# Performance work log

Hardware: AMD Instinct MI355X
Metric: run time of the kernel (lower is better)

## Reference

```python
"""Hybrid decoder block with parallel head groups: an S5 diagonal state-space group and a gated DeltaNet group.

Inputs:
  x : (BATCH, SEQ, D_MODEL) float32 residual stream
  p : (DEPTH, BATCH, SEQ, PLE_DIM) float32 per-layer input embeddings
  plus all learned parameters (stacked over DEPTH).
Output:
  (BATCH, SEQ, D_MODEL) float32, after the final RMSNorm.

Per layer: h += W_out [S5(u_s) * silu(z_s) ; GDN(q,k,v) * silu(z_d)] with all branch inputs taken
from one combined input projection of RMSNorm(h); then h += sigmoid(h W_g) * RMSNorm(p[i] W_p).
"""
import math
import jax, jax.numpy as jnp
from jax import lax

D_MODEL = 1024
BATCH = 16
SEQ = 2048
DEPTH = 1

D_MIX = D_MODEL
D_SSM = D_MIX // 2
D_DN = D_MIX - D_SSM
SSM_GROUP = 16
SSM_GROUPS = D_SSM // SSM_GROUP
SSM_STATE = 64
DN_HEAD_DIM = 128
DN_HEADS = D_DN // DN_HEAD_DIM
DN_CONV = 4
DN_CHUNK = 64
PLE_DIM = 256
NORM_EPS = 1e-6

SPLIT_1 = D_SSM
SPLIT_2 = SPLIT_1 + D_SSM
SPLIT_3 = SPLIT_2 + D_DN
SPLIT_4 = SPLIT_3 + D_DN
SPLIT_5 = SPLIT_4 + D_DN
SPLIT_6 = SPLIT_5 + D_DN
SPLIT_7 = SPLIT_6 + DN_HEADS
D_IN_PROJ = SPLIT_7 + DN_HEADS


def rms_norm(x, g):
    xf = x.astype(jnp.float32)
    y = xf * lax.rsqrt(jnp.mean(xf * xf, axis=-1, keepdims=True) + NORM_EPS)
    return (y * g.astype(jnp.float32)).astype(x.dtype)


def l2_normalize(x):
    return x * lax.rsqrt(jnp.sum(x * x, axis=-1, keepdims=True) + NORM_EPS)


def _complex_linear_combine(earlier, later):
    a1r, a1i, b1r, b1i = earlier
    a2r, a2i, b2r, b2i = later
    ar = a2r * a1r - a2i * a1i
    ai = a2r * a1i + a2i * a1r
    br = a2r * b1r - a2i * b1i + b2r
    bi = a2r * b1i + a2i * b1r + b2i
    return (ar, ai, br, bi)


def s5_branch(u, A_re, A_im, B_re, B_im, C_re, C_im, D, log_dt, w_glu, b_glu):
    """S5 MIMO diagonal SSM per group of 16 channels, ZOH discretisation, then GELU + GLU.
    u: (B, L, D_SSM) -> (B, L, D_SSM) float32"""
    f32 = jnp.float32
    bsz, L, _ = u.shape
    uf = u.astype(f32)
    ug = uf.reshape(bsz, L, SSM_GROUPS, SSM_GROUP)
    dt = jnp.exp(log_dt.astype(f32))[:, None]
    lr = A_re.astype(f32)
    li = A_im.astype(f32)
    mag = jnp.exp(lr * dt)
    ang = li * dt
    ab_r = mag * jnp.cos(ang)
    ab_i = mag * jnp.sin(ang)
    den = lr * lr + li * li
    nr = ab_r - 1.0
    ni = ab_i
    cr = (nr * lr + ni * li) / den
    ci = (ni * lr - nr * li) / den
    Br = B_re.astype(f32)
    Bi = B_im.astype(f32)
    bb_r = cr[..., None] * Br - ci[..., None] * Bi
    bb_i = cr[..., None] * Bi + ci[..., None] * Br
    bu_r = jnp.einsum('gph,blgh->blgp', bb_r, ug)
    bu_i = jnp.einsum('gph,blgh->blgp', bb_i, ug)
    a_r = jnp.broadcast_to(ab_r, (1, L) + ab_r.shape)
    a_i = jnp.broadcast_to(ab_i, (1, L) + ab_i.shape)
    _, _, s_r, s_i = lax.associative_scan(_complex_linear_combine, (a_r, a_i, bu_r, bu_i), axis=1)
    y = (jnp.einsum('ghp,blgp->blgh', C_re.astype(f32), s_r)
         - jnp.einsum('ghp,blgp->blgh', C_im.astype(f32), s_i))
    y = y.reshape(bsz, L, D_SSM) + D.astype(f32) * uf
    y = jax.nn.gelu(y)
    y = y * jax.nn.sigmoid(y @ w_glu.astype(f32) + b_glu.astype(f32))
    return y


def causal_depthwise_conv(x, w):
    K, C = w.shape
    return lax.conv_general_dilated(x, w[:, None, :], window_strides=(1,), padding=((K - 1, 0),),
                                    dimension_numbers=('NWC', 'WIO', 'NWC'), feature_group_count=C)


def chunk_gated_delta_rule(q, k, v, g, beta):
    """q,k: (B,L,H,Dk) (q pre-scaled), v: (B,L,H,Dv), g: log decay (B,L,H), beta: (B,L,H).
    Recurrence S_t = exp(g_t) S_{t-1} (I - beta_t k_t k_t^T) + beta_t k_t v_t^T, o_t = S_t^T q_t."""
    f32 = jnp.float32
    bsz, L, H, Dk = q.shape
    Dv = v.shape[-1]
    C = DN_CHUNK
    N = L // C

    def to_chunks(t):
        return t.reshape(bsz, N, C, H, -1).transpose(0, 1, 3, 2, 4)

    q, k, v = to_chunks(q), to_chunks(k), to_chunks(v)
    g = g.reshape(bsz, N, C, H).transpose(0, 1, 3, 2)
    beta = beta.reshape(bsz, N, C, H).transpose(0, 1, 3, 2)
    g = jnp.cumsum(g, axis=-1)
    causal = jnp.tril(jnp.ones((C, C), dtype=bool))
    strict = jnp.tril(jnp.ones((C, C), dtype=bool), k=-1)
    diff = g[..., :, None] - g[..., None, :]
    decay = jnp.where(causal, jnp.exp(jnp.where(causal, diff, 0.0)), 0.0)
    k_beta = k * beta[..., None]
    v_beta = v * beta[..., None]
    lower = jnp.where(strict, jnp.einsum('bnhid,bnhjd->bnhij', k_beta, k) * decay, 0.0)
    tri = lower + jnp.eye(C, dtype=f32)
    rhs = jnp.concatenate([v_beta, k_beta * jnp.exp(g)[..., None]], axis=-1)
    sol = lax.linalg.triangular_solve(tri, rhs, left_side=True, lower=True, unit_diagonal=True)
    u = sol[..., :Dv]
    w = sol[..., Dv:]
    attn_intra = jnp.where(causal, jnp.einsum('bnhid,bnhjd->bnhij', q, k) * decay, 0.0)

    def step(S, inp):
        q_c, k_c, u_c, w_c, g_c, a_c = inp
        v_new = u_c - jnp.einsum('bhck,bhkv->bhcv', w_c, S)
        o = (jnp.einsum('bhck,bhkv->bhcv', q_c * jnp.exp(g_c)[..., None], S)
             + jnp.einsum('bhij,bhjv->bhiv', a_c, v_new))
        g_last = g_c[..., -1]
        k_dec = k_c * jnp.exp(g_last[..., None] - g_c)[..., None]
        S = S * jnp.exp(g_last)[..., None, None] + jnp.einsum('bhck,bhcv->bhkv', k_dec, v_new)
        return S, o

    xs = tuple(jnp.moveaxis(t, 1, 0) for t in (q, k, u, w, g, attn_intra))
    S0 = jnp.zeros((bsz, H, Dk, Dv), dtype=f32)
    _, o = lax.scan(step, S0, xs)
    o = jnp.moveaxis(o, 0, 1).transpose(0, 1, 3, 2, 4).reshape(bsz, L, H, Dv)
    return o


def gated_deltanet_branch(q, k, v, z, b_raw, a_raw, conv_w, A_log, dt_bias, norm_g):
    """Gated DeltaNet head group. q,k,v,z: (B,L,D_DN); b_raw,a_raw: (B,L,DN_HEADS) -> (B,L,D_DN)"""
    f32 = jnp.float32
    bsz, L, _ = q.shape
    qkv = jnp.concatenate([q, k, v], axis=-1).astype(f32)
    qkv = jax.nn.silu(causal_depthwise_conv(qkv, conv_w.astype(f32)))
    q, k, v = jnp.split(qkv, [D_DN, 2 * D_DN], axis=-1)
    q = l2_normalize(q.reshape(bsz, L, DN_HEADS, DN_HEAD_DIM)) * (DN_HEAD_DIM ** -0.5)
    k = l2_normalize(k.reshape(bsz, L, DN_HEADS, DN_HEAD_DIM))
    v = v.reshape(bsz, L, DN_HEADS, DN_HEAD_DIM)
    beta = jax.nn.sigmoid(b_raw.astype(f32))
    g = -jnp.exp(A_log.astype(f32)) * jax.nn.softplus(a_raw.astype(f32) + dt_bias.astype(f32))
    o = chunk_gated_delta_rule(q, k, v, g, beta)
    zf = z.astype(f32).reshape(bsz, L, DN_HEADS, DN_HEAD_DIM)
    o = rms_norm(o, norm_g) * jax.nn.silu(zf)
    return o.reshape(bsz, L, D_DN)


def setup_inputs(seed: int = 0) -> dict:
    key = jax.random.key(seed)
    ks = jax.random.split(key, 24)
    f32 = jnp.float32
    nrm = lambda k, s, sc: jax.random.normal(k, s, f32) * sc
    x = jax.random.normal(ks[0], (BATCH, SEQ, D_MODEL), f32)
    p = jax.random.normal(ks[1], (DEPTH, BATCH, SEQ, PLE_DIM), f32)
    norm_mix_g = 1.0 + nrm(ks[2], (DEPTH, D_MODEL), 0.02)
    w_in = nrm(ks[3], (DEPTH, D_MODEL, D_IN_PROJ), D_MODEL ** -0.5)
    n_idx = jnp.arange(SSM_STATE, dtype=f32)
    ssm_A_re = -0.5 + nrm(ks[4], (DEPTH, SSM_GROUPS, SSM_STATE), 0.01)
    ssm_A_im = math.pi * n_idx + nrm(ks[5], (DEPTH, SSM_GROUPS, SSM_STATE), 0.01)
    ssm_B_re = nrm(ks[6], (DEPTH, SSM_GROUPS, SSM_STATE, SSM_GROUP), (2 * SSM_GROUP) ** -0.5)
    ssm_B_im = nrm(ks[7], (DEPTH, SSM_GROUPS, SSM_STATE, SSM_GROUP), (2 * SSM_GROUP) ** -0.5)
    ssm_C_re = nrm(ks[8], (DEPTH, SSM_GROUPS, SSM_GROUP, SSM_STATE), SSM_STATE ** -0.5)
    ssm_C_im = nrm(ks[9], (DEPTH, SSM_GROUPS, SSM_GROUP, SSM_STATE), SSM_STATE ** -0.5)
    ssm_D = nrm(ks[10], (DEPTH, D_SSM), 1.0)
    ssm_log_dt = jax.random.uniform(ks[11], (DEPTH, SSM_GROUPS), f32, math.log(1e-3), math.log(1e-1))
    ssm_w_glu = nrm(ks[12], (DEPTH, D_SSM, D_SSM), D_SSM ** -0.5)
    ssm_b_glu = nrm(ks[13], (DEPTH, D_SSM), 0.01)
    dn_conv_w = nrm(ks[14], (DEPTH, DN_CONV, 3 * D_DN), DN_CONV ** -0.5)
    dn_A_log = jnp.log(jax.random.uniform(ks[15], (DEPTH, DN_HEADS), f32, 1.0, 16.0))
    dt0 = jnp.exp(jax.random.uniform(ks[16], (DEPTH, DN_HEADS), f32, math.log(1e-3), math.log(1e-1)))
    dn_dt_bias = dt0 + jnp.log(-jnp.expm1(-dt0))
    dn_norm_g = 1.0 + nrm(ks[17], (DEPTH, DN_HEAD_DIM), 0.02)
    w_out = nrm(ks[18], (DEPTH, D_MIX, D_MODEL), D_MIX ** -0.5)
    w_ple_proj = nrm(ks[19], (DEPTH, PLE_DIM, D_MODEL), PLE_DIM ** -0.5)
    ple_norm_g = 1.0 + nrm(ks[20], (DEPTH, D_MODEL), 0.02)
    w_ple_gate = nrm(ks[21], (DEPTH, D_MODEL, D_MODEL), D_MODEL ** -0.5)
    final_norm_g = 1.0 + nrm(ks[22], (D_MODEL,), 0.02)
    return {"x": x, "p": p, "norm_mix_g": norm_mix_g, "w_in": w_in,
            "ssm_A_re": ssm_A_re, "ssm_A_im": ssm_A_im, "ssm_B_re": ssm_B_re, "ssm_B_im": ssm_B_im,
            "ssm_C_re": ssm_C_re, "ssm_C_im": ssm_C_im, "ssm_D": ssm_D, "ssm_log_dt": ssm_log_dt,
            "ssm_w_glu": ssm_w_glu, "ssm_b_glu": ssm_b_glu,
            "dn_conv_w": dn_conv_w, "dn_A_log": dn_A_log, "dn_dt_bias": dn_dt_bias, "dn_norm_g": dn_norm_g,
            "w_out": w_out, "w_ple_proj": w_ple_proj, "ple_norm_g": ple_norm_g, "w_ple_gate": w_ple_gate,
            "final_norm_g": final_norm_g}


def reference(x, p, norm_mix_g, w_in, ssm_A_re, ssm_A_im, ssm_B_re, ssm_B_im, ssm_C_re, ssm_C_im,
              ssm_D, ssm_log_dt, ssm_w_glu, ssm_b_glu, dn_conv_w, dn_A_log, dn_dt_bias, dn_norm_g,
              w_out, w_ple_proj, ple_norm_g, w_ple_gate, final_norm_g):
    h = x
    for i in range(DEPTH):
        a = rms_norm(h, norm_mix_g[i])
        proj = a @ w_in[i]
        u_s, z_s, q, k, v, z_d, b_raw, a_raw = jnp.split(
            proj, [SPLIT_1, SPLIT_2, SPLIT_3, SPLIT_4, SPLIT_5, SPLIT_6, SPLIT_7], axis=-1)
        y_s = s5_branch(u_s, ssm_A_re[i], ssm_A_im[i], ssm_B_re[i], ssm_B_im[i], ssm_C_re[i],
                        ssm_C_im[i], ssm_D[i], ssm_log_dt[i], ssm_w_glu[i], ssm_b_glu[i])
        y_s = y_s * jax.nn.silu(z_s.astype(jnp.float32))
        y_d = gated_deltanet_branch(q, k, v, z_d, b_raw, a_raw, dn_conv_w[i], dn_A_log[i],
                                    dn_dt_bias[i], dn_norm_g[i])
        mix = jnp.concatenate([y_s, y_d], axis=-1).astype(h.dtype) @ w_out[i]
        h = h + mix
        e = rms_norm(p[i] @ w_ple_proj[i], ple_norm_g[i])
        h = h + jax.nn.sigmoid(h @ w_ple_gate[i]) * e
    return rms_norm(h, final_norm_g)
```

## Files before the change

### kernel.hip

```cpp
#include <hip/hip_runtime.h>
#include <hip/hip_cooperative_groups.h>
#include <cstdio>
namespace cg = cooperative_groups;

#ifndef REP0
#define REP0 1
#endif
#ifndef REP1
#define REP1 1
#endif
#ifndef REP2
#define REP2 1
#endif
#ifndef REP3
#define REP3 1
#endif
#ifndef REP4
#define REP4 1
#endif
#ifndef MULTI_LAUNCH
#define MULTI_LAUNCH 0
#endif

typedef _Float16 h16;
// ... 641 lines not shown
    const float sc = sEG[t];
    h16x8 o;
#pragma unroll
    for (int e = 0; e < 4; ++e) { o[e] = (h16)((float)lo[e] * sc); o[4 + e] = (h16)((float)hi[e] * sc); }
    *(h16x8*)(QGPi + t * 128 + ((cpos ^ (t & 15)) << 3)) = o;
  }
#pragma unroll 2
  for (int rr = 0; rr < 4; ++rr) {
    const int idx = tid + 256 * rr, dk = idx >> 3, cpos = idx & 7, k2 = cpos >> 2, q = cpos & 3;
    h16x8 o;
#pragma unroll
    for (int e = 0; e < 8; ++e) {
      const int t = k2 * 32 + (e < 4 ? 4 * q + e : 16 + 4 * q + (e - 4));
      o[e] = (h16)((float)KH[t * 136 + dk] * sEL[t]);
    }
    *(h16x8*)(KDTi + dk * 64 + ((cpos ^ (dk & 7)) << 3)) = o;
  }
  const float Glast = sG[63];
  if (tid == 0) DL[item] = expf(Glast);
  __syncthreads();
}

template <int NB>
__device__ __forceinline__ void glds_copy(const h16* __restrict__ g, unsigned char* l) {
#pragma unroll
  for (int i = 0; i < NB / 4096; ++i) {
    const int off = threadIdx.x * 16 + i * 4096;
    __builtin_amdgcn_global_load_lds((const unsigned*)((const unsigned char*)g + off), (unsigned*)(l + off), 16, 0, 0);
  }
}
#define RAW_BARRIER() do { asm volatile("s_waitcnt lgkmcnt(0)" ::: "memory"); __builtin_amdgcn_s_barrier(); asm volatile("" ::: "memory"); } while (0)

__device__ void gdn_chain(const Params& p, int bh, unsigned char* smem) {
  const int tid = threadIdx.x, w = tid >> 6, lane = tid & 63, fr = lane & 15, fq = lane >> 4;
  const float* DL = (const float*)(p.ws + OFF_DL);
  const h16* WPb = (const h16*)(p.ws + OFF_WP) + (size_t)bh * 32 * 64 * 128;
  const h16* KDTb = (const h16*)(p.ws + OFF_KDT) + (size_t)bh * 32 * 128 * 64;
  h16* UTb = (h16*)(p.ws + OFF_UT) + (size_t)bh * 32 * 128 * 64;
  h16* SFb = (h16*)((unsigned char*)p.out + OUT_OFF_SF) + (size_t)bh * 32 * 128 * 128;
  f32x4 S[8][2];
#pragma unroll
  for (int i = 0; i < 8; ++i) { S[i][0] = f32x4{0.f, 0.f, 0.f, 0.f}; S[i][1] = f32x4{0.f, 0.f, 0.f, 0.f}; }
  h16x4 uR[4][2];
  const int uoff = (w * 32 + fr) * 64 + fq * 4;
  glds_copy<16384>(WPb, smem); glds_copy<16384>(KDTb, smem + 16384);
#pragma unroll
  for (int mt = 0; mt < 4; ++mt)
#pragma unroll
    for (int nt = 0; nt < 2; ++nt) uR[mt][nt] = *(const h16x4*)(UTb + uoff + nt * 1024 + mt * 16);
  float dl = DL[bh * 32];
  asm volatile("s_waitcnt vmcnt(0)" ::: "memory");
  RAW_BARRIER();
  for (int c = 0; c < 32; ++c) {
    const int cn = (c + 1 < 32) ? c + 1 : 31;
    const unsigned char* LW = smem + (c & 1) * 32768;
    const unsigned char* LK = LW + 16384;
    unsigned char* LWn = smem + ((c + 1) & 1) * 32768;
    f32x4 uf[4][2];
#pragma unroll
    for (int mt = 0; mt < 4; ++mt)
#pragma unroll
      for (int nt = 0; nt < 2; ++nt)
#pragma unroll
        for (int r = 0; r < 4; ++r) uf[mt][nt][r] = (float)uR[mt][nt][r];
    const float dlc = dl;
    asm volatile("" ::: "memory");
    h16x8 sfr[4][2];
#pragma unroll
    for (int ks = 0; ks < 4; ++ks) { sfr[ks][0] = pack8(S[2 * ks][0], S[2 * ks + 1][0]); sfr[ks][1] = pack8(S[2 * ks][1], S[2 * ks + 1][1]); }
#pragma unroll
    for (int ks = 0; ks < 4; ++ks)
#pragma unroll
      for (int nt = 0; nt < 2; ++nt)
        *(h16x8*)(SFb + ((size_t)(c * 4 + ks) * 8 + w * 2 + nt) * 512 + lane * 8) = sfr[ks][nt];
    glds_copy<16384>(WPb + (size_t)cn * 64 * 128, LWn);
    glds_copy<16384>(KDTb + (size_t)cn * 128 * 64, LWn + 16384);
#pragma unroll
    for (int mt = 0; mt < 4; ++mt)
#pragma unroll
      for (int nt = 0; nt < 2; ++nt)
        uR[mt][nt] = *(const h16x4*)(UTb + (size_t)cn * 128 * 64 + uoff + nt * 1024 + mt * 16);
    dl = DL[bh * 32 + cn];
    asm volatile("" ::: "memory");
    f32x4 vn[4][2];
#pragma unroll
    for (int mt = 0; mt < 4; ++mt) { vn[mt][0] = f32x4{0.f, 0.f, 0.f, 0.f}; vn[mt][1] = vn[mt][0]; }
#pragma unroll
    for (int ks = 0; ks < 4; ++ks)
#pragma unroll
      for (int mt = 0; mt < 4; ++mt) {
        h16x8 aw = *(const h16x8*)(LW + (mt * 16 + fr) * 256 + (((ks * 4 + fq) ^ fr) << 4));
        vn[mt][0] = MFMA(aw, sfr[ks][0], vn[mt][0]);
        vn[mt][1] = MFMA(aw, sfr[ks][1], vn[mt][1]);
      }
#pragma unroll
    for (int mt = 0; mt < 4; ++mt)
#pragma unroll
      for (int r = 0; r < 4; ++r) { vn[mt][0][r] = uf[mt][0][r] - vn[mt][0][r]; vn[mt][1][r] = uf[mt][1][r] - vn[mt][1][r]; }
    h16x8 vfr[2][2];
#pragma unroll
    for (int k2 = 0; k2 < 2; ++k2) { vfr[k2][0] = pack8(vn[2 * k2][0], vn[2 * k2 + 1][0]); vfr[k2][1] = pack8(vn[2 * k2][1], vn[2 * k2 + 1][1]); }
    if (c + 1 < 32) {
#pragma unroll
      for (int k2 = 0; k2 < 2; ++k2)
#pragma unroll
        for (int nt = 0; nt < 2; ++nt)
          *(h16x8*)(UTb + (size_t)c * 128 * 64 + ((size_t)k2 * 8 + w * 2 + nt) * 512 + lane * 8) = vfr[k2][nt];
    }
#pragma unroll
    for (int dkt = 0; dkt < 8; ++dkt) {
      f32x4 s0 = S[dkt][0], s1 = S[dkt][1];
#pragma unroll
      for (int r = 0; r < 4; ++r) { s0[r] *= dlc; s1[r] *= dlc; }
#pragma unroll
      for (int k2 = 0; k2 < 2; ++k2) {
        h16x8 ak = *(const h16x8*)(LK + (dkt * 16 + fr) * 128 + (((k2 * 4 + fq) ^ (fr & 7)) << 4));
        s0 = MFMA(ak, vfr[k2][0], s0);
        s1 = MFMA(ak, vfr[k2][1], s1);
      }
      S[dkt][0] = s0; S[dkt][1] = s1;
    }
    asm volatile("s_waitcnt vmcnt(0)" ::: "memory");
    RAW_BARRIER();
    if (c + 1 == 32) {
#pragma unroll
      for (int k2 = 0; k2 < 2; ++k2)
#pragma unroll
        for (int nt = 0; nt < 2; ++nt)
          *(h16x8*)(UTb + (size_t)c * 128 * 64 + ((size_t)k2 * 8 + w * 2 + nt) * 512 + lane * 8) = vfr[k2][nt];
    }
  }
  asm volatile("s_waitcnt vmcnt(0)" ::: "memory");
  __syncthreads();
}

__device__ void gdn_out_item(const Params& p, int item, unsigned char* smem) {
  unsigned char* LQ = smem;
  unsigned char* LA = smem + 16384;
  float* red = (float*)(smem + 24576);
  const int tid = threadIdx.x, w = tid >> 6, lane = tid & 63, fr = lane & 15, fq = lane >> 4;
  const int c = item & 31, h = (item >> 5) & 3, b = item >> 7;
  h16* MIXIN = (h16*)(p.ws + OFF_MIXIN);
  const h16* QGPi = (const h16*)(p.ws + OFF_QGP) + (size_t)item * 64 * 128;
  const h16* ATPi = (const h16*)(p.ws + OFF_ATP) + (size_t)item * 64 * 64;
  const h16* VFi = (const h16*)(p.ws + OFF_UT) + (size_t)item * 128 * 64;
  const h16* SFi = (const h16*)((unsigned char*)p.out + OUT_OFF_SF) + (size_t)item * 128 * 128;
  const h16* ZTi = (const h16*)((unsigned char*)p.out + OUT_OFF_ZT) + (size_t)item * 128 * 64;
  glds_copy<16384>(QGPi, LQ); glds_copy<8192>(ATPi, LA);
  h16x8 sfr[4][2], vfr[2][2];
#pragma unroll
  for (int ks = 0; ks < 4; ++ks)
#pragma unroll
    for (int nt = 0; nt < 2; ++nt) sfr[ks][nt] = *(const h16x8*)(SFi + ((size_t)ks * 8 + w * 2 + nt) * 512 + lane * 8);
#pragma unroll
  for (int k2 = 0; k2 < 2; ++k2)
#pragma unroll
    for (int nt = 0; nt < 2; ++nt) vfr[k2][nt] = *(const h16x8*)(VFi + ((size_t)k2 * 8 + w * 2 + nt) * 512 + lane * 8);
  h16x4 zR[4][2];
#pragma unroll
  for (int mt = 0; mt < 4; ++mt)
#pragma unroll
    for (int nt = 0; nt < 2; ++nt) zR[mt][nt] = *(const h16x4*)(ZTi + (size_t)(w * 32 + nt * 16 + fr) * 64 + mt * 16 + fq * 4);
  asm volatile("s_waitcnt vmcnt(0)" ::: "memory");
  __syncthreads();
  f32x4 o[4][2];
#pragma unroll
  for (int mt = 0; mt < 4; ++mt) {
    f32x4 o0 = {0.f, 0.f, 0.f, 0.f}, o1 = {0.f, 0.f, 0.f, 0.f};
#pragma unroll
    for (int ks = 0; ks < 4; ++ks) {
      h16x8 aq = *(const h16x8*)(LQ + (mt * 16 + fr) * 256 + (((ks * 4 + fq) ^ fr) << 4));
      o0 = MFMA(aq, sfr[ks][0], o0);
      o1 = MFMA(aq, sfr[ks][1], o1);
    }
#pragma unroll
    for (int k2 = 0; k2 < 2; ++k2) {
      h16x8 aa = *(const h16x8*)(LA + (mt * 16 + fr) * 128 + (((k2 * 4 + fq) ^ (fr & 7)) << 4));
      o0 = MFMA(aa, vfr[k2][0], o0);
      o1 = MFMA(aa, vfr[k2][1], o1);
    }
    o[mt][0] = o0; o[mt][1] = o1;
  }
#pragma unroll
  for (int mt = 0; mt < 4; ++mt)
#pragma unroll
    for (int r = 0; r < 4; ++r) {
      float s = o[mt][0][r] * o[mt][0][r] + o[mt][1][r] * o[mt][1][r];
      s = sum16(s);
      if (fr == 0) red[w * 64 + mt * 16 + 4 * fq + r] = s;
    }
  __syncthreads();
#pragma unroll
  for (int mt = 0; mt < 4; ++mt)
#pragma unroll
    for (int r = 0; r < 4; ++r) {
      const int tl = mt * 16 + 4 * fq + r;
      const float tot = red[tl] + red[64 + tl] + red[128 + tl] + red[192 + tl];
      const float rstd = rsqrtf(tot * (1.f / 128.f) + 1e-6f);
      const size_t tok = (size_t)b * SEQ + c * 64 + tl;
      h16* yp = MIXIN + tok * 1024 + 512 + h * 128 + w * 32 + fr;
      yp[0] = (h16)(o[mt][0][r] * rstd * (float)zR[mt][0][r]);
      yp[16] = (h16)(o[mt][1][r] * rstd * (float)zR[mt][1][r]);
    }
  __syncthreads();
}

#define XB_TMO      128
#define XB_XCNT(j)  (256  + 64 * (j))
#define XB_XSUB(j)  (1280 + 64 * (j))
#define XB_XGEN(j)  (2304 + 64 * (j))
#define XB_TOP      3328
#define XB_TOPGEN   3392
#define XCD_BAR_WORDS 3456
#define XB_SPIN_CAP (1u << 18)
#define LAS __attribute__((address_space(3)))

__device__ __forceinline__ unsigned xb_ld(unsigned* p)              { return __hip_atomic_load(p, __ATOMIC_RELAXED, __HIP_MEMORY_SCOPE_AGENT); }
__device__ __forceinline__ unsigned xb_add(unsigned* p, unsigned v) { return __hip_atomic_fetch_add(p, v, __ATOMIC_RELAXED, __HIP_MEMORY_SCOPE_AGENT); }
__device__ __forceinline__ unsigned xb_xcc_id() { return (unsigned)__builtin_amdgcn_s_getreg((3 << 11) | 20) & 0xFu; }
#define XB_SPIN(cond, bar) do { unsigned _sp = 0; while (cond) { __builtin_amdgcn_s_sleep(1); \
    if ((++_sp & 255u) == 0u) { if (xb_ld(&(bar)[XB_TMO])) break; if (_sp > XB_SPIN_CAP) { atomicAdd(&(bar)[XB_TMO], 1u); break; } } } } while (0)

struct XcdBarrier {
    unsigned* bar; unsigned x;
    volatile LAS unsigned* st;
};

__device__ __forceinline__ XcdBarrier xcd_barrier_post(unsigned* bar, volatile LAS unsigned* st) {
    XcdBarrier b; b.bar = bar; b.x = xb_xcc_id(); b.st = st;
    if (threadIdx.x == 0) (void)xb_add(&bar[XB_XCNT(b.x)], 1u);
    return b;
}
__device__ __forceinline__ void xcd_barrier_complete(unsigned* bar, unsigned x, unsigned& nloc, unsigned& nx) {
    const unsigned G = gridDim.x * gridDim.y * gridDim.z;
    unsigned sum, cnt, mine, sp = 0u;
    for (;;) {
        sum = 0u; cnt = 0u; mine = 0u;
#pragma unroll
        for (unsigned j = 0; j < 16; ++j) { const unsigned c = xb_ld(&bar[XB_XCNT(j)]); sum += c; cnt += (c > 0u) ? 1u : 0u; mine = (j == x) ? c : mine; }
        if (sum == G) break;
        __builtin_amdgcn_s_sleep(1);
        if ((++sp & 255u) == 0u) { if (xb_ld(&bar[XB_TMO])) break; if (sp > XB_SPIN_CAP) { atomicAdd(&bar[XB_TMO], 1u); break; } }
    }
    nloc = mine > 0u ? mine : 1u; nx = cnt > 0u ? cnt : 1u;
}

__device__ __forceinline__ void xcd_barrier(const XcdBarrier& b) {
    asm volatile("s_waitcnt vmcnt(0)" ::: "memory");
    __syncthreads();
    if (threadIdx.x == 0) {
        unsigned* bar = b.bar;
        __builtin_amdgcn_s_waitcnt(0);
        unsigned nloc = b.st[0], nx = b.st[1];
        if (nloc == 0u) { xcd_barrier_complete(bar, b.x, nloc, nx); b.st[0] = nloc; b.st[1] = nx; }
        const unsigned old = xb_add(&bar[XB_XSUB(b.x)], 1u);
        const unsigned gen = old / nloc;
        if (old + 1u == (gen + 1u) * nloc) {
            __builtin_amdgcn_fence(__ATOMIC_RELEASE, "agent");
            asm volatile("s_waitcnt vmcnt(0)" ::: "memory");
            const unsigned og = xb_add(&bar[XB_TOP], 1u);
            const unsigned tg = og / nx;
            if (og + 1u == (tg + 1u) * nx) xb_add(&bar[XB_TOPGEN], 1u);
            else XB_SPIN(xb_ld(&bar[XB_TOPGEN]) == tg, bar);
            __builtin_amdgcn_fence(__ATOMIC_ACQUIRE, "agent");
            xb_add(&bar[XB_XGEN(b.x)], 1u);
            asm volatile("s_waitcnt vmcnt(0)" ::: "memory");
        } else {
            XB_SPIN(xb_ld(&bar[XB_XGEN(b.x)]) == gen, bar);
            __builtin_amdgcn_fence(__ATOMIC_ACQUIRE, "agent");
            asm volatile("s_waitcnt vmcnt(0)" ::: "memory");
        }
    }
    __syncthreads();
}

#ifndef ONLY_PH
#define ONLY_PH -1
#endif
#define RUNPH(n) ((ONLY_PH < 0 || ONLY_PH == (n)) && p.ph_lo <= (n) && (n) <= p.ph_hi)
#define SYNCPH(n) do { if (p.ph_lo <= (n) && (n) < p.ph_hi) xcd_barrier(xb); } while (0)
__global__ void __launch_bounds__(256, 2) hymba_mega(Params p) {
  __shared__ __attribute__((aligned(16))) unsigned char smem[SMEM_BYTES];
  cg::grid_group grid = cg::this_grid();
  const int bid = blockIdx.x, nb = gridDim.x;
  if (p.ph_lo < 0) grid.sync();
  XcdBarrier xb;
  {
    volatile LAS unsigned* st = (volatile LAS unsigned*)(smem + SMEM_BYTES - 16);
    if (threadIdx.x == 0) { st[0] = 0u; st[1] = 0u; st[2] = 0u; st[3] = 0u; }
    __syncthreads();
    if (p.ph_lo < p.ph_hi) xb = xcd_barrier_post((unsigned*)(p.ws + OFF_BAR), st);
    else { xb.bar = (unsigned*)(p.ws + OFF_BAR); xb.x = 0; xb.st = st; }
  }
  {
    if (RUNPH(0)) for (int rep = 0; rep < REP0; ++rep) {
      if (rep) grid.sync();
      phase0(p, smem);
    }
    SYNCPH(0);
    if (RUNPH(1)) for (int rep = 0; rep < REP1; ++rep) {
      if (rep) grid.sync();
      const h16* A0 = (const h16*)((unsigned char*)p.out + OUT_OFF_A0);
      const h16* W = (const h16*)(p.ws + OFF_WIN);
      for (int t = bid; t < 256 * 25; t += nb) gemm_tile<EPI_PROJ>(p, A0, 1024, W, 1024, 1024, (t / 25) * 128, (t % 25) * 128, smem);
    }
    SYNCPH(1);
    if (RUNPH(2)) for (int rep = 0; rep < REP2; ++rep) {
      if (rep) grid.sync();
      for (int it = bid; it < 512 + 2048; it += nb) {
        if (it < 2048) gdn_pre_item(p, it, smem);
        else ssm_item(p, (it - 2048) >> 5, (it - 2048) & 31, smem);
      }
    }
    SYNCPH(2);
    if (RUNPH(3)) {
      if (bid < 64) gdn_chain(p, bid, smem);
      unsigned* ctr = (unsigned*)(p.ws + OFF_CTR);
      volatile int* bc = (volatile int*)(smem + SMEM_BYTES - 4);
      const h16* YPRE = (const h16*)((unsigned char*)p.out + OUT_OFF_YPRE);
      for (;;) {
        __syncthreads();
        if (threadIdx.x == 0) *bc = (int)atomicAdd(ctr, 1u);
        __syncthreads();
        const int t = *bc;
        if (t >= 1024 + 2048) break;
        if (t < 1024) gemm_tile<EPI_GLU>(p, YPRE, 512, (const h16*)(p.ws + OFF_WGLU), 512, 512, (t >> 2) * 128, (t & 3) * 128, smem);
        else gemm_tile<EPI_PLE>(p, (const h16*)(p.ws + OFF_PB), 256, (const h16*)(p.ws + OFF_WPP), 256, 256, ((t - 1024) >> 3) * 128, ((t - 1024) & 7) * 128, smem);
      }
    }
    SYNCPH(3);
    if (RUNPH(4)) {
      for (int it = bid; it < 2048; it += nb) gdn_out_item(p, it, smem);
    }
    SYNCPH(4);
    if (RUNPH(5)) {
      for (int t = bid; t < 2048; t += nb)
        gemm_tile<EPI_OUT>(p, (const h16*)(p.ws + OFF_MIXIN), 1024, (const h16*)(p.ws + OFF_WOUT), 1024, 1024, (t >> 3) * 128, (t & 7) * 128, smem);
    }
    SYNCPH(5);
    if (RUNPH(6)) {
      for (int t = bid; t < 2048; t += nb)
        gemm_tile<EPI_GATE>(p, (const h16*)(p.ws + OFF_PROJ), 1024, (const h16*)(p.ws + OFF_WGATE), 1024, 1024, (t >> 3) * 128, (t & 7) * 128, smem);
    }
    SYNCPH(6);
    if (RUNPH(7)) {
      const int wid = threadIdx.x >> 6, lane = threadIdx.x & 63;
      const float* OPART = (const float*)(p.ws + OFF_OPART);
      const float4* g4 = (const float4*)p.in[I_FING];
      const h16* H2B = (const h16*)(p.ws + OFF_MIXIN);
      for (int row = bid * 4 + wid; row < T_TOK; row += nb * 4) {
        float s = (lane < 8) ? OPART[(size_t)row * 8 + lane] : 0.f;
        const h16x8 a = *(const h16x8*)(H2B + (size_t)row * 1024 + lane * 8);
        const h16x8 b = *(const h16x8*)(H2B + (size_t)row * 1024 + 512 + lane * 8);
        s = wave_sum(s);
        const float rstd = rsqrtf(s * (1.f / 1024.f) + 1e-6f);
        float4* orow = (float4*)(p.out + (size_t)row * 1024);
        const float4 g0 = g4[lane * 2], g1 = g4[lane * 2 + 1], g2 = g4[128 + lane * 2], g3 = g4[128 + lane * 2 + 1];
        float4 o0, o1, o2, o3;
        o0.x = (float)a[0] * rstd * g0.x; o0.y = (float)a[1] * rstd * g0.y; o0.z = (float)a[2] * rstd * g0.z; o0.w = (float)a[3] * rstd * g0.w;
        o1.x = (float)a[4] * rstd * g1.x; o1.y = (float)a[5] * rstd * g1.y; o1.z = (float)a[6] * rstd * g1.z; o1.w = (float)a[7] * rstd * g1.w;
        o2.x = (float)b[0] * rstd * g2.x; o2.y = (float)b[1] * rstd * g2.y; o2.z = (float)b[2] * rstd * g2.z; o2.w = (float)b[3] * rstd * g2.w;
        o3.x = (float)b[4] * rstd * g3.x; o3.y = (float)b[5] * rstd * g3.y; o3.z = (float)b[6] * rstd * g3.z; o3.w = (float)b[7] * rstd * g3.w;
        orow[lane * 2] = o0; orow[lane * 2 + 1] = o1; orow[128 + lane * 2] = o2; orow[128 + lane * 2 + 1] = o3;
      }
    }
  }
}

extern "C" void kernel_launch(void* const* d_in, const int* in_sizes, int n_in, void* d_out, int out_size, void* d_ws, size_t ws_size,
                              hipStream_t stream) {
  static int grid_blocks = 0;
  if (!grid_blocks) {
    int dev = 0, cus = 0, per_cu = 0;
    hipGetDevice(&dev);
    hipDeviceGetAttribute(&cus, hipDeviceAttributeMultiprocessorCount, dev);
    hipOccupancyMaxActiveBlocksPerMultiprocessor(&per_cu, hymba_mega, 256, 0);
    if (per_cu > 2) per_cu = 2;
    if (per_cu < 1) per_cu = 1;
    grid_blocks = cus * per_cu;
  }
  if (n_in != 23 || ws_size < WS_END || out_size != T_TOK * 1024) {
    fprintf(stderr, "kernel_launch: unexpected sizes n_in=%d ws=%zu (need %zu) out=%d\n", n_in, ws_size, (size_t)WS_END, out_size);
    return;
  }
  Params p{};
  for (int i = 0; i < 23; ++i) p.in[i] = (const float*)d_in[i];
  p.out = (float*)d_out;
  p.ws = (unsigned char*)d_ws;
  if (hipMemsetAsync((unsigned char*)d_ws + OFF_BAR, 0, 16384, stream) != hipSuccess) { fprintf(stderr, "kernel_launch: memset of control words failed\n"); return; }
#if MULTI_LAUNCH
  for (int ph = 0; ph < NPH; ++ph) {
    p.ph_lo = ph; p.ph_hi = ph;
    hipLaunchKernelGGL(hymba_mega, dim3(grid_blocks), dim3(256), 0, stream, p);
  }
#else
  p.ph_lo = 0; p.ph_hi = NPH - 1;
  void* args[] = {&p};
  hipError_t e = hipLaunchCooperativeKernel((void*)hymba_mega, dim3(grid_blocks), dim3(256), args, 0, stream);
  if (e != hipSuccess) fprintf(stderr, "cooperative launch failed: %s (grid %d)\n", hipGetErrorString(e), grid_blocks);
#endif
}
```

Baseline: 1.139 ms.

## Remap GEMM tiles so each XCD owns a contiguous row band

Reassigns GEMM tile indices in the projection, GLU/PLE, output and gate phases so blocks on the same XCD (bid & 7) work on a contiguous band of 32 row tiles, grouped 8 rows at a time for L2 reuse within each XCD. The dynamic work counter for the GLU/PLE phase is split into eight per-XCD counters spaced apart to avoid contention. The aim is fewer L2 misses and cross-die traffic on MI355X, at the cost of losing global load balancing across XCDs in the dynamic phase. The per-XCD counters must also be reset correctly in the unseen code.

After: 1.103 ms. 1.03x faster.

```diff
diff --git a/kernel.hip b/kernel.hip
--- a/kernel.hip
+++ b/kernel.hip
@@ -967,7 +967,12 @@
       if (rep) grid.sync();
       const h16* A0 = (const h16*)((unsigned char*)p.out + OUT_OFF_A0);
       const h16* W = (const h16*)(p.ws + OFF_WIN);
-      for (int t = bid; t < 256 * 25; t += nb) gemm_tile<EPI_PROJ>(p, A0, 1024, W, 1024, 1024, (t / 25) * 128, (t % 25) * 128, smem);
+      const int xl = bid & 7, nxb = nb >> 3;
+      if (nb & 7) { for (int t = bid; t < 256 * 25; t += nb) gemm_tile<EPI_PROJ>(p, A0, 1024, W, 1024, 1024, (t / 25) * 128, (t % 25) * 128, smem); }
+      else for (int u = bid >> 3; u < 800; u += nxb) {
+        const int mb = u / 200, v = u % 200;
+        gemm_tile<EPI_PROJ>(p, A0, 1024, W, 1024, 1024, (xl * 32 + mb * 8 + (v & 7)) * 128, (v >> 3) * 128, smem);
+      }
     }
     SYNCPH(1);
     if (RUNPH(2)) for (int rep = 0; rep < REP2; ++rep) {
@@ -980,17 +985,18 @@
     SYNCPH(2);
     if (RUNPH(3)) {
       if (bid < 64) gdn_chain(p, bid, smem);
-      unsigned* ctr = (unsigned*)(p.ws + OFF_CTR);
+      const int xl = bid & 7;
+      unsigned* ctr = (unsigned*)(p.ws + OFF_CTR) + xl * 16;
       volatile int* bc = (volatile int*)(smem + SMEM_BYTES - 4);
       const h16* YPRE = (const h16*)((unsigned char*)p.out + OUT_OFF_YPRE);
       for (;;) {
         __syncthreads();
         if (threadIdx.x == 0) *bc = (int)atomicAdd(ctr, 1u);
         __syncthreads();
-        const int t = *bc;
-        if (t >= 1024 + 2048) break;
-        if (t < 1024) gemm_tile<EPI_GLU>(p, YPRE, 512, (const h16*)(p.ws + OFF_WGLU), 512, 512, (t >> 2) * 128, (t & 3) * 128, smem);
-        else gemm_tile<EPI_PLE>(p, (const h16*)(p.ws + OFF_PB), 256, (const h16*)(p.ws + OFF_WPP), 256, 256, ((t - 1024) >> 3) * 128, ((t - 1024) & 7) * 128, smem);
+        const int u = *bc;
+        if (u >= 128 + 256) break;
+        if (u < 128) gemm_tile<EPI_GLU>(p, YPRE, 512, (const h16*)(p.ws + OFF_WGLU), 512, 512, (xl * 32 + (u >> 2)) * 128, (u & 3) * 128, smem);
+        else gemm_tile<EPI_PLE>(p, (const h16*)(p.ws + OFF_PB), 256, (const h16*)(p.ws + OFF_WPP), 256, 256, (xl * 32 + ((u - 128) >> 3)) * 128, ((u - 128) & 7) * 128, smem);
       }
     }
     SYNCPH(3);
@@ -999,13 +1005,17 @@
     }
     SYNCPH(4);
     if (RUNPH(5)) {
-      for (int t = bid; t < 2048; t += nb)
-        gemm_tile<EPI_OUT>(p, (const h16*)(p.ws + OFF_MIXIN), 1024, (const h16*)(p.ws + OFF_WOUT), 1024, 1024, (t >> 3) * 128, (t & 7) * 128, smem);
+      const int xl = bid & 7, nxb = nb >> 3;
+      if (nb & 7) { for (int t = bid; t < 2048; t += nb) gemm_tile<EPI_OUT>(p, (const h16*)(p.ws + OFF_MIXIN), 1024, (const h16*)(p.ws + OFF_WOUT), 1024, 1024, (t >> 3) * 128, (t & 7) * 128, smem); }
+      else for (int u = bid >> 3; u < 256; u += nxb)
+        gemm_tile<EPI_OUT>(p, (const h16*)(p.ws + OFF_MIXIN), 1024, (const h16*)(p.ws + OFF_WOUT), 1024, 1024, (xl * 32 + (u >> 6) * 8 + (u & 7)) * 128, ((u >> 3) & 7) * 128, smem);
     }
     SYNCPH(5);
     if (RUNPH(6)) {
-      for (int t = bid; t < 2048; t += nb)
-        gemm_tile<EPI_GATE>(p, (const h16*)(p.ws + OFF_PROJ), 1024, (const h16*)(p.ws + OFF_WGATE), 1024, 1024, (t >> 3) * 128, (t & 7) * 128, smem);
+      const int xl = bid & 7, nxb = nb >> 3;
+      if (nb & 7) { for (int t = bid; t < 2048; t += nb) gemm_tile<EPI_GATE>(p, (const h16*)(p.ws + OFF_PROJ), 1024, (const h16*)(p.ws + OFF_WGATE), 1024, 1024, (t >> 3) * 128, (t & 7) * 128, smem); }
+      else for (int u = bid >> 3; u < 256; u += nxb)
+        gemm_tile<EPI_GATE>(p, (const h16*)(p.ws + OFF_PROJ), 1024, (const h16*)(p.ws + OFF_WGATE), 1024, 1024, (xl * 32 + (u >> 6) * 8 + (u & 7)) * 128, ((u >> 3) & 7) * 128, smem);
     }
     SYNCPH(6);
     if (RUNPH(7)) {
```
